# Kernel optimization log

Hardware: AMD Instinct MI355X
Metric: run time of the kernel (lower is better)

## Reference

```python
"""Two layers of a conditioned hybrid decoder trunk (Hymba-style parallel head groups).

Each layer (macaron, pre-RMSNorm, adaLN shift/scale/gate from the conditioning vector c):
  h = h + 1/2 * gate1 * SwiGLU_1(mod1(RMSNorm(h)))
  h = h + gate2 * W_out[ SGU_heads(P) || DilatedAttn_heads(P) ],  P = mod2(RMSNorm(h)) @ W_in
  h = h + 1/2 * gate3 * SwiGLU_2(mod3(RMSNorm(h)))
followed by one final RMSNorm.

Mixer A: chunked causal spatial gating unit (gMLP): u * (tril(W_s) v + b) inside 128-position chunks, 4 heads of 128 channels.
Mixer B: causal LongNet mixture of dilated sliding-window attentions, 8 heads of 64 with rotary; each head runs the
(window, dilation) patterns (128,1), (512,4), (2048,16) on residue-class subsequences (keys gathered by stride) and the
branch outputs are combined weighted by their softmax denominators.

Inputs: x (BATCH, SEQ, D_MODEL), c (BATCH, D_MODEL), per-layer stacked weights. Output: (BATCH, SEQ, D_MODEL).
"""
import math
import jax, jax.numpy as jnp
from jax import lax

D_MODEL = 1024
BATCH = 8
SEQ = 4096
DEPTH = 2

MIX_WIDTH = D_MODEL
SGU_WIDTH = MIX_WIDTH // 2
SGU_HEADS = 4
SGU_HEAD_DIM = SGU_WIDTH // SGU_HEADS
CHUNK = 128
ATT_WIDTH = MIX_WIDTH - SGU_WIDTH
ATT_HEADS = 8
ATT_HEAD_DIM = ATT_WIDTH // ATT_HEADS
DILATED_PATTERNS = ((128, 1), (512, 4), (2048, 16))
ATT_BLOCK = 128
ROPE_THETA = 10000.0
D_FF = 2816
IN_WIDTH = 2 * SGU_WIDTH + 3 * ATT_WIDTH
N_ADA = 9
EPS = 1e-6


def rmsnorm(x, g):
    xf = x.astype(jnp.float32)
    y = xf * lax.rsqrt(jnp.mean(xf * xf, axis=-1, keepdims=True) + EPS)
    return (y * g.astype(jnp.float32)).astype(x.dtype)


def modulate(h, shift, scale):
    return h * (1.0 + scale[:, None, :]) + shift[:, None, :]


def swiglu(y, w_gate, w_up, w_down):
    return (jax.nn.silu(y @ w_gate) * (y @ w_up)) @ w_down


def rope_tables(S, dh, dtype):
    inv = ROPE_THETA ** (-jnp.arange(0, dh, 2, dtype=jnp.float32) / dh)
    ang = jnp.arange(S, dtype=jnp.float32)[:, None] * inv[None, :]
    ang = jnp.concatenate([ang, ang], axis=-1)
    return jnp.cos(ang)[:, None, :].astype(dtype), jnp.sin(ang)[:, None, :].astype(dtype)


def apply_rope(t, cos, sin):
    half = t.shape[-1] // 2
    rot = jnp.concatenate([-t[..., half:], t[..., :half]], axis=-1)
    return t * cos + rot * sin


def spatial_gating(u, v, ln_g, ln_b, w_s, b_s):
    """Chunked causal gMLP spatial gating. u, v: (B,S,H,dh); w_s: (H,CHUNK,CHUNK); b_s: (H,CHUNK)."""
    B, S, H, dh = u.shape
    u = jax.nn.gelu(u)
    v = jax.nn.gelu(v)
    vf = v.astype(jnp.float32)
    mu = jnp.mean(vf, axis=-1, keepdims=True)
    var = jnp.mean(jnp.square(vf - mu), axis=-1, keepdims=True)
    vn = ((vf - mu) * lax.rsqrt(var + EPS)).astype(v.dtype) * ln_g + ln_b
    vc = vn.reshape(B, S // CHUNK, CHUNK, H, dh)
    causal = jnp.tril(jnp.ones((CHUNK, CHUNK), dtype=bool))
    ws = jnp.where(causal[None], w_s, jnp.zeros_like(w_s))
    z = jnp.einsum('hij,bnjhc->bnihc', ws, vc) + b_s.T[None, None, :, :, None]
    return u * z.reshape(B, S, H, dh)


def dilated_branch(q, k, v, window, dil):
    """Causal dilated sliding-window attention: query t attends t - i*dil, i = 0..window//dil.
    q,k,v: (B,S,H,dh). Returns output (B,S,H,dh) f32 and log-sum-exp (B,S,H) f32."""
    B, S, H, dh = q.shape
    n_back = window // dil
    span = dil * ATT_BLOCK
    S_pad = -(-S // span) * span
    L = S_pad // dil
    nb = L // ATT_BLOCK

    def to_blocks(t):
        t = jnp.pad(t, ((0, 0), (0, S_pad - S), (0, 0), (0, 0)))
        t = t.reshape(B, L, dil, H, dh).transpose(0, 2, 3, 1, 4)
        return t.reshape(B, dil, H, nb, ATT_BLOCK, dh)

    def with_prev(t):
        prev = jnp.concatenate([jnp.zeros_like(t[:, :, :, :1]), t[:, :, :, :-1]], axis=3)
        return jnp.concatenate([prev, t], axis=4)

    qb = to_blocks(q)
    kk = with_prev(to_blocks(k))
    vv = with_prev(to_blocks(v))
    s = jnp.einsum('brhnqd,brhnkd->brhnqk', qb, kk,
                   preferred_element_type=jnp.float32) * (1.0 / math.sqrt(dh))
    qi = jnp.arange(ATT_BLOCK)[:, None]
    ki = jnp.arange(2 * ATT_BLOCK)[None, :]
    diff = qi + ATT_BLOCK - ki
    band = (diff >= 0) & (diff <= n_back)
    valid = (jnp.arange(nb)[:, None, None] > 0) | (ki[None] >= ATT_BLOCK)
    mask = band[None] & valid
    s = jnp.where(mask, s, -jnp.inf)
    m = jnp.max(s, axis=-1, keepdims=True)
    p = jnp.exp(s - m)
    den = jnp.sum(p, axis=-1, keepdims=True)
    o = jnp.einsum('brhnqk,brhnkd->brhnqd', p, vv.astype(jnp.float32)) / den
    lse = (m + jnp.log(den))[..., 0]
    o = o.reshape(B, dil, H, L, dh).transpose(0, 3, 1, 2, 4).reshape(B, S_pad, H, dh)[:, :S]
    lse = lse.reshape(B, dil, H, L).transpose(0, 3, 1, 2).reshape(B, S_pad, H)[:, :S]
    return o, lse


def dilated_mixture(q, k, v):
    outs, lses = [], []
    for window, dil in DILATED_PATTERNS:
        o, lse = dilated_branch(q, k, v, window, dil)
        outs.append(o)
        lses.append(lse)
    w = jax.nn.softmax(jnp.stack(lses, axis=0), axis=0)
    o = jnp.sum(w[..., None] * jnp.stack(outs, axis=0), axis=0)
    return o.astype(q.dtype)


def setup_inputs(seed: int = 0) -> dict:
    key = jax.random.key(seed)
    ks = jax.random.split(key, 20)
    f32 = jnp.float32
    nrm = lambda k, shape, scale: jax.random.normal(k, shape, f32) * scale
    return {
        "x": nrm(ks[0], (BATCH, SEQ, D_MODEL), 1.0),
        "c": nrm(ks[1], (BATCH, D_MODEL), 1.0),
        "ada_w": nrm(ks[2], (DEPTH, D_MODEL, N_ADA * D_MODEL), D_MODEL ** -0.5),
        "ada_b": nrm(ks[3], (DEPTH, N_ADA * D_MODEL), 0.02),
        "norm_g": 1.0 + nrm(ks[4], (DEPTH, 3, D_MODEL), 0.02),
        "ffn1_wg": nrm(ks[5], (DEPTH, D_MODEL, D_FF), D_MODEL ** -0.5),
        "ffn1_wu": nrm(ks[6], (DEPTH, D_MODEL, D_FF), D_MODEL ** -0.5),
        "ffn1_wd": nrm(ks[7], (DEPTH, D_FF, D_MODEL), D_FF ** -0.5),
        "ffn2_wg": nrm(ks[8], (DEPTH, D_MODEL, D_FF), D_MODEL ** -0.5),
        "ffn2_wu": nrm(ks[9], (DEPTH, D_MODEL, D_FF), D_MODEL ** -0.5),
        "ffn2_wd": nrm(ks[10], (DEPTH, D_FF, D_MODEL), D_FF ** -0.5),
        "w_in": nrm(ks[11], (DEPTH, D_MODEL, IN_WIDTH), D_MODEL ** -0.5),
        "sgu_ln_g": 1.0 + nrm(ks[12], (DEPTH, SGU_HEADS, SGU_HEAD_DIM), 0.02),
        "sgu_ln_b": nrm(ks[13], (DEPTH, SGU_HEADS, SGU_HEAD_DIM), 0.02),
        "sgu_w": nrm(ks[14], (DEPTH, SGU_HEADS, CHUNK, CHUNK), CHUNK ** -0.5),
        "sgu_b": 1.0 + nrm(ks[15], (DEPTH, SGU_HEADS, CHUNK), 0.02),
        "w_out": nrm(ks[16], (DEPTH, MIX_WIDTH, D_MODEL), MIX_WIDTH ** -0.5),
        "final_g": 1.0 + nrm(ks[17], (D_MODEL,), 0.02),
    }


def reference(x, c, ada_w, ada_b, norm_g, ffn1_wg, ffn1_wu, ffn1_wd, ffn2_wg, ffn2_wu, ffn2_wd,
              w_in, sgu_ln_g, sgu_ln_b, sgu_w, sgu_b, w_out, final_g):
    B, S, D = x.shape
    cos, sin = rope_tables(S, ATT_HEAD_DIM, x.dtype)
    c_act = jax.nn.silu(c)
    h = x
    for l in range(DEPTH):
        mod = c_act @ ada_w[l] + ada_b[l]
        sh1, sc1, g1, sh2, sc2, g2, sh3, sc3, g3 = jnp.split(mod, N_ADA, axis=-1)

        y = modulate(rmsnorm(h, norm_g[l, 0]), sh1, sc1)
        h = h + 0.5 * g1[:, None, :] * swiglu(y, ffn1_wg[l], ffn1_wu[l], ffn1_wd[l])

        y = modulate(rmsnorm(h, norm_g[l, 1]), sh2, sc2)
        proj = y @ w_in[l]
        u_a, v_a, q_b, k_b, v_b = jnp.split(
            proj, [SGU_WIDTH, 2 * SGU_WIDTH, 2 * SGU_WIDTH + ATT_WIDTH, 2 * SGU_WIDTH + 2 * ATT_WIDTH], axis=-1)
        u_a = u_a.reshape(B, S, SGU_HEADS, SGU_HEAD_DIM)
        v_a = v_a.reshape(B, S, SGU_HEADS, SGU_HEAD_DIM)
        out_a = spatial_gating(u_a, v_a, sgu_ln_g[l], sgu_ln_b[l], sgu_w[l], sgu_b[l])
        q_b = apply_rope(q_b.reshape(B, S, ATT_HEADS, ATT_HEAD_DIM), cos, sin)
        k_b = apply_rope(k_b.reshape(B, S, ATT_HEADS, ATT_HEAD_DIM), cos, sin)
        v_b = v_b.reshape(B, S, ATT_HEADS, ATT_HEAD_DIM)
        out_b = dilated_mixture(q_b, k_b, v_b)
        mixed = jnp.concatenate([out_a.reshape(B, S, SGU_WIDTH), out_b.reshape(B, S, ATT_WIDTH)], axis=-1)
        h = h + g2[:, None, :] * (mixed @ w_out[l])

        y = modulate(rmsnorm(h, norm_g[l, 2]), sh3, sc3)
        h = h + 0.5 * g3[:, None, :] * swiglu(y, ffn2_wg[l], ffn2_wu[l], ffn2_wd[l])
    return rmsnorm(h, final_g)
```

## Files before the change

kernel.hip:

```cpp
#include <hip/hip_runtime.h>
#include <hip/hip_cooperative_groups.h>
#include <cstdio>
namespace cg = cooperative_groups;

#define LAS __attribute__((address_space(3)))
#define DI __device__ __forceinline__
typedef unsigned short bf16_t;
typedef short bf16x8 __attribute__((ext_vector_type(8)));
typedef short s16x4 __attribute__((ext_vector_type(4)));
typedef float f32x4 __attribute__((ext_vector_type(4)));
typedef float f32x2 __attribute__((ext_vector_type(2)));
typedef float f32x16 __attribute__((ext_vector_type(16)));
typedef unsigned u32x4 __attribute__((ext_vector_type(4)));
typedef unsigned u32x2 __attribute__((ext_vector_type(2)));

constexpr int DM = 1024, NB = 8, SEQ = 4096, MTOK = NB * SEQ, FF = 2816, INW = 2560, NADA = 9;
constexpr int NTHR = 512;
constexpr float EPS = 1e-6f;

constexpr size_t SZ_UP = (size_t)2 * FF * DM * 2;
constexpr size_t SZ_DN = (size_t)DM * FF * 2;
constexpr size_t SZ_IN = (size_t)INW * DM * 2;
constexpr size_t SZ_OUT = (size_t)DM * DM * 2;
constexpr size_t WS_UP = 0;
constexpr size_t WS_DN = WS_UP + 4 * SZ_UP;
constexpr size_t WS_IN = WS_DN + 4 * SZ_DN;
constexpr size_t WS_OUT = WS_IN + 2 * SZ_IN;
constexpr size_t WS_SGUW = WS_OUT + 2 * SZ_OUT;
constexpr size_t WS_MOD = WS_SGUW + (size_t)2 * 4 * 128 * 128 * 2;
constexpr size_t WS_ROPE = WS_MOD + (size_t)2 * 8 * 9216 * 4;
constexpr size_t WS_Y = WS_ROPE + (size_t)4096 * 32 * 8;
constexpr size_t WS_PG = WS_Y + (size_t)MTOK * DM * 2;
constexpr size_t WS_BAR = WS_PG + (size_t)MTOK * FF * 2;
constexpr size_t WS_END = WS_BAR + 16384;

struct Params {
    const float *x, *c, *ada_w, *ada_b, *norm_g, *f1g, *f1u, *f1d, *f2g, *f2u, *f2d, *w_in, *sgu_ln_g, *sgu_ln_b, *sgu_w, *sgu_b, *w_out, *final_g;
    float* out; unsigned char* ws;
};

DI int launder_v(int x) { asm volatile("" : "+v"(x)); return x; }
template <class T> DI T* launder_p(T* q) { asm volatile("" : "+s"(q)); return q; }
DI float bf2f(unsigned short v) { return __uint_as_float((unsigned)v << 16); }
DI unsigned short f2bf(float f) { unsigned u = __float_as_uint(f); u += 0x7fffu + ((u >> 16) & 1u); return (unsigned short)(u >> 16); }
DI unsigned cvt_pk_bf16(float lo, float hi) { unsigned r; asm("v_cvt_pk_bf16_f32 %0, %1, %2" : "=v"(r) : "v"(lo), "v"(hi)); return r; }
DI float fast_exp2(float x) { return __builtin_amdgcn_exp2f(x); }
DI float fast_rcp(float x) { return __builtin_amdgcn_rcpf(x); }
DI float silu_f(float x) { return x * fast_rcp(1.0f + fast_exp2(-1.4426950409f * x)); }
DI float gelu_tanh_f(float x) { const float t = 0.7978845608f * (x + 0.044715f * x * x * x); return x * fast_rcp(1.0f + fast_exp2(-2.8853900818f * t)); }

namespace pg8 {
constexpr int BM = 256, BK = 64, HALF = 128, HTB = HALF * BK * 2, STAGE_BYTES = 8 * HTB, NXCD = 8, WGM = 8;
DI int lds_byte(int r, int c) { const int st = (r >> 4) * 2 + (c >> 5), rr = r & 15, cc = c & 31, ob = rr * 64 + cc * 2; return st * 1024 + (ob ^ (((ob >> 9) & 1) << 5)); }
DI void stage_rc(int b, int& R, int& C) { const int st = b / 1024, sb = b % 1024, swz = sb ^ (((sb >> 9) & 1) << 5); R = (st >> 1) * 16 + swz / 64; C = (st & 1) * 32 + (swz % 64) / 2; }
DI int perm32(int rho) { const int n = rho >> 4, i = rho & 15; return 8 * (i >> 2) + 4 * n + (i & 3); }
struct Unit { int pm, pn; };
struct Gemm { const bf16_t* A; const bf16_t* Bt; int M, N, K; };
struct StaticOrder {
    int nM, nN, nwg, G, c;
    DI void init(int M, int N, int G_, int c_) { nM = M / BM; nN = N / BM; nwg = nM * nN; G = G_; c = c_; }
    DI bool next(int i, Unit& u) const {
        const long L = (long)i * G + c; if (L >= nwg) return false;
        int wgid = (int)L; { const int q = nwg / NXCD, r = nwg % NXCD, xcd = wgid % NXCD, off = wgid / NXCD; wgid = (xcd < r ? xcd * (q + 1) : r * (q + 1) + (xcd - r) * q) + off; }
        const int nig = WGM * nN, gid = wgid / nig, fm = gid * WGM, gsz = (nM - fm) < WGM ? (nM - fm) : WGM;
        u.pm = fm + ((wgid % nig) % gsz); u.pn = (wgid % nig) / gsz; return true;
    }
};

template <class Epi>
DI void gemm_phase(LAS unsigned char* lds, const Gemm g, const StaticOrder& S, const Epi& E) {
    const int tid = launder_v(threadIdx.x), wid = __builtin_amdgcn_readfirstlane(tid >> 6), lane = tid & 63, wr = wid >> 2, wc = wid & 3, fr = lane & 15, fq = lane >> 4;
    const int K = g.K, nt = K / BK;
    unsigned voffA[2], voffB[2];
#pragma unroll
    for (int i = 0; i < 2; ++i) { int R, C; stage_rc(tid * 16 + i * 8192, R, C); const int Rb = Epi::PERM ? ((R & ~31) + perm32(R & 31)) : R;
// ... 58 lines not shown
            PG8_STAGE(PG8_SB(1, 1), b3 + hstep, voffB);
            PG8_WAIT_V(6); PG8_BAR; PG8_MMA(1, 1, At, B1); PG8_BAR;
        }
        E(acc, cur, wr, wc, fr, fq);
        if (!has_next) break;
#pragma unroll
        for (int a = 0; a < 2; ++a)
#pragma unroll
            for (int b = 0; b < 2; ++b)
#pragma unroll
                for (int m = 0; m < 4; ++m)
#pragma unroll
                    for (int n = 0; n < 2; ++n) acc[a][b][m][n] = (f32x4){0.f, 0.f, 0.f, 0.f};
        cur = nxt; cA = nA; cB = nB; ++ui;
    }
    PG8_WAIT_V(0);
    if (wr == 0) PG8_BAR;
    PG8_BAR;
#undef PG8_SA
#undef PG8_SB
#undef PG8_STAGE
#undef PG8_LDA
#undef PG8_LDB
#undef PG8_MMA
#undef PG8_WAIT_V
#undef PG8_WAIT_L
#undef PG8_BAR
#undef PG8_SCHED
}
}

struct EpiSwiglu {
    static constexpr bool PERM = true;
    bf16_t* G;
    DI void operator()(const f32x4 (&acc)[2][2][4][2], const pg8::Unit& u, int wr, int wc, int fr, int fq) const {
        const int row0 = u.pm * 256 + wr * 64 + fr, col0 = u.pn * 128 + wc * 32 + 8 * fq;
#pragma unroll
        for (int ai = 0; ai < 2; ++ai)
#pragma unroll
            for (int m = 0; m < 4; ++m) {
                bf16_t* rowp = G + (size_t)(row0 + ai * 128 + m * 16) * FF + col0;
                const f32x4 g0 = acc[ai][0][m][0], g1 = acc[ai][0][m][1], u0 = acc[ai][1][m][0], u1 = acc[ai][1][m][1];
                u32x4 w;
                w.x = cvt_pk_bf16(silu_f(g0[0]) * u0[0], silu_f(g0[1]) * u0[1]); w.y = cvt_pk_bf16(silu_f(g0[2]) * u0[2], silu_f(g0[3]) * u0[3]);
                w.z = cvt_pk_bf16(silu_f(g1[0]) * u1[0], silu_f(g1[1]) * u1[1]); w.w = cvt_pk_bf16(silu_f(g1[2]) * u1[2], silu_f(g1[3]) * u1[3]);
                *(u32x4*)rowp = w;
            }
    }
};
struct EpiResid {
    static constexpr bool PERM = false;
    const float* hin; float* hout; const float* gate; float gscale;
    DI void operator()(const f32x4 (&acc)[2][2][4][2], const pg8::Unit& u, int wr, int wc, int fr, int fq) const {
        const int row0 = u.pm * 256 + wr * 64 + fr, col0 = u.pn * 256 + wc * 32 + 4 * fq, b = (u.pm * 256) / SEQ;
        f32x4 gv[2][2];
#pragma unroll
        for (int bj = 0; bj < 2; ++bj)
#pragma unroll
            for (int n = 0; n < 2; ++n) gv[bj][n] = *(const f32x4*)(gate + (size_t)b * (NADA * DM) + col0 + bj * 128 + n * 16) * gscale;
#pragma unroll
        for (int ai = 0; ai < 2; ++ai)
#pragma unroll
            for (int m = 0; m < 4; ++m) {
                const size_t off = (size_t)(row0 + ai * 128 + m * 16) * DM + col0;
#pragma unroll
                for (int bj = 0; bj < 2; ++bj)
#pragma unroll
                    for (int n = 0; n < 2; ++n) {
                        const f32x4 hv = *(const f32x4*)(hin + off + bj * 128 + n * 16);
                        *(f32x4*)(hout + off + bj * 128 + n * 16) = hv + gv[bj][n] * acc[ai][bj][m][n];
                    }
            }
    }
};
struct EpiIn {
    static constexpr bool PERM = true;
    bf16_t* P; const float* rope;
    DI void operator()(const f32x4 (&acc)[2][2][4][2], const pg8::Unit& u, int wr, int wc, int fr, int fq) const {
        const int row0 = u.pm * 256 + wr * 64 + fr, col0 = u.pn * 256 + wc * 32 + 8 * fq, kind = u.pn >> 1;
        const int i0 = 16 * (wc & 1) + 4 * fq;
        const float qs = (kind == 2) ? 0.125f * 1.4426950409f : 1.0f;
#pragma unroll
        for (int ai = 0; ai < 2; ++ai)
#pragma unroll
            for (int m = 0; m < 4; ++m) {
                const int row = row0 + ai * 128 + m * 16, pos = row & (SEQ - 1);
                bf16_t* rowp = P + (size_t)row * INW + col0;
                f32x4 cs0 = {1.f, 0.f, 1.f, 0.f}, cs1 = {1.f, 0.f, 1.f, 0.f};
                if (kind == 2 || kind == 3) { const f32x4* rp = (const f32x4*)(rope + ((size_t)pos * 32 + i0) * 2); cs0 = rp[0]; cs1 = rp[1]; }
#pragma unroll
                for (int bj = 0; bj < 2; ++bj) {
                    f32x4 v0 = acc[ai][bj][m][0], v1 = acc[ai][bj][m][1];
                    if (kind <= 1) {
#pragma unroll
                        for (int j = 0; j < 4; ++j) { v0[j] = gelu_tanh_f(v0[j]); v1[j] = gelu_tanh_f(v1[j]); }
                    } else if (kind <= 3) {
                        const float c[4] = {cs0[0], cs0[2], cs1[0], cs1[2]}, s[4] = {cs0[1], cs0[3], cs1[1], cs1[3]};
#pragma unroll
                        for (int j = 0; j < 4; ++j) { const float x1 = v0[j], x2 = v1[j]; v0[j] = (x1 * c[j] - x2 * s[j]) * qs; v1[j] = (x2 * c[j] + x1 * s[j]) * qs; }
                    }
                    u32x4 w; w.x = cvt_pk_bf16(v0[0], v0[1]); w.y = cvt_pk_bf16(v0[2], v0[3]); w.z = cvt_pk_bf16(v1[0], v1[1]); w.w = cvt_pk_bf16(v1[2], v1[3]);
                    *(u32x4*)(rowp + bj * 128) = w;
                }
            }
    }
};

DI void tr_tile(const float* src, int ld_src, int srccol0, int k0, bf16_t* dst, int ld_dst, int n0, bool rperm, LAS float* tile, int tid) {
#pragma unroll
    for (int i = 0; i < 2; ++i) {
        const int idx = tid + i * NTHR, row = idx >> 4, c4 = idx & 15;
        const f32x4 v = *(const f32x4*)(src + (size_t)(k0 + row) * ld_src + srccol0 + c4 * 4);
        LAS float* t = tile + row * 65 + c4 * 4; t[0] = v[0]; t[1] = v[1]; t[2] = v[2]; t[3] = v[3];
    }
    __syncthreads();
    const int p = tid >> 3, kc = (tid & 7) * 8;
    const int pp = rperm ? (4 * (p >> 3) + (p & 3) + 32 * ((p >> 2) & 1)) : p;
    float v[8];
#pragma unroll
    for (int j = 0; j < 8; ++j) v[j] = tile[(kc + j) * 65 + pp];
    u32x4 w; w.x = cvt_pk_bf16(v[0], v[1]); w.y = cvt_pk_bf16(v[2], v[3]); w.z = cvt_pk_bf16(v[4], v[5]); w.w = cvt_pk_bf16(v[6], v[7]);
    *(u32x4*)(dst + (size_t)(n0 + p) * ld_dst + k0 + kc) = w;
    __syncthreads();
}

constexpr int IT_MOD = 288;
constexpr int IT_ROPE = 256, IT_SGUW = 256;
constexpr int T_UP = 88 * 16, T_DN = 16 * 44, T_IN = 40 * 16, T_OUT = 16 * 16;
constexpr int IT_UP0 = IT_MOD + IT_ROPE + IT_SGUW, IT_DN0 = IT_UP0 + 4 * T_UP, IT_IN0 = IT_DN0 + 4 * T_DN, IT_OUT0 = IT_IN0 + 2 * T_IN, IT_END = IT_OUT0 + 2 * T_OUT;

DI void prelude_phase(const Params& p, LAS unsigned char* lds, int tid) {
    unsigned char* ws = p.ws;
    for (int it = blockIdx.x; it < IT_END; it += gridDim.x) {
        if (it < IT_MOD) {
            const int l = it / 144, cb = it % 144;
            LAS float* s = (LAS float*)lds; LAS float* red = (LAS float*)(lds + 32768);
            for (int i = tid; i < NB * DM; i += NTHR) s[i] = silu_f(p.c[i]);
// ... 23 lines not shown
            const float inv = exp2f(-(float)i * (13.287712379549449f / 32.0f));
            const float ang = (float)pos * inv;
            const double rev = (double)ang * 0.15915494309189535;
            const float fr = (float)(rev - floor(rev));
            f32x2 cs; cs.x = __builtin_amdgcn_cosf(fr); cs.y = __builtin_amdgcn_sinf(fr);
            ((f32x2*)(ws + WS_ROPE))[idx] = cs;
        } else if (it < IT_UP0) {
            const int idx = (it - IT_MOD - IT_ROPE) * NTHR + tid, j = idx & 127, i = (idx >> 7) & 127;
            ((bf16_t*)(ws + WS_SGUW))[idx] = (j <= i) ? f2bf(p.sgu_w[idx]) : (bf16_t)0;
        } else if (it < IT_DN0) {
            const int r = it - IT_UP0, lf = r / T_UP, t = r % T_UP, nb = t >> 4, kb = t & 15, l = lf >> 1, f = lf & 1;
            const int n0 = nb * 64, tl = n0 >> 8, half = (n0 >> 7) & 1, j0 = n0 & 127;
            const float* src = (f ? (half ? p.f2u : p.f2g) : (half ? p.f1u : p.f1g)) + (size_t)l * DM * FF;
            tr_tile(src, FF, tl * 128 + j0, kb * 64, (bf16_t*)(ws + WS_UP + (size_t)lf * SZ_UP), DM, n0, false, (LAS float*)lds, tid);
        } else if (it < IT_IN0) {
            const int r = it - IT_DN0, lf = r / T_DN, t = r % T_DN, nb = t / 44, kb = t % 44, l = lf >> 1, f = lf & 1;
            const float* src = (f ? p.f2d : p.f1d) + (size_t)l * FF * DM;
            tr_tile(src, DM, nb * 64, kb * 64, (bf16_t*)(ws + WS_DN + (size_t)lf * SZ_DN), FF, nb * 64, false, (LAS float*)lds, tid);
        } else if (it < IT_OUT0) {
            const int r = it - IT_IN0, l = r / T_IN, t = r % T_IN, nb = t >> 4, kb = t & 15, n0 = nb * 64;
            tr_tile(p.w_in + (size_t)l * DM * INW, INW, n0, kb * 64, (bf16_t*)(ws + WS_IN + (size_t)l * SZ_IN), DM, n0, (n0 >= 1024 && n0 < 2048), (LAS float*)lds, tid);
        } else {
            const int r = it - IT_OUT0, l = r / T_OUT, t = r % T_OUT, nb = t >> 4, kb = t & 15;
            tr_tile(p.w_out + (size_t)l * DM * DM, DM, nb * 64, kb * 64, (bf16_t*)(ws + WS_OUT + (size_t)l * SZ_OUT), DM, nb * 64, false, (LAS float*)lds, tid);
        }
    }
}

DI float wave_sum(float v) {
#pragma unroll
    for (int o = 32; o >= 1; o >>= 1) v += __shfl_xor(v, o);
    return v;
}
DI void norm_phase(const float* h, const float* g, const float* sh, const float* sc, bf16_t* y, int tid) {
    tid = launder_v(tid);
    const int wave = tid >> 6, lane = tid & 63;
    for (int row = blockIdx.x * 8 + wave; row < MTOK; row += gridDim.x * 8) {
        const int b = row / SEQ;
        const float* hp = h + (size_t)row * DM;
        f32x4 v[4]; float ss = 0.f;
#pragma unroll
        for (int i = 0; i < 4; ++i) { v[i] = *(const f32x4*)(hp + i * 256 + lane * 4); ss += v[i][0] * v[i][0] + v[i][1] * v[i][1] + v[i][2] * v[i][2] + v[i][3] * v[i][3]; }
        ss = wave_sum(ss);
        const float rstd = rsqrtf(ss * (1.0f / DM) + EPS);
#pragma unroll
        for (int i = 0; i < 4; ++i) {
            const int col = i * 256 + lane * 4;
            const f32x4 gv = *(const f32x4*)(g + col), sv = *(const f32x4*)(sc + (size_t)b * (NADA * DM) + col), hv = *(const f32x4*)(sh + (size_t)b * (NADA * DM) + col);
            float o[4];
#pragma unroll
            for (int j = 0; j < 4; ++j) o[j] = v[i][j] * rstd * gv[j] * (1.0f + sv[j]) + hv[j];
            u32x2 w; w.x = cvt_pk_bf16(o[0], o[1]); w.y = cvt_pk_bf16(o[2], o[3]);
            *(u32x2*)(y + (size_t)row * DM + col) = w;
        }
    }
}
DI void final_norm_phase(float* h, const float* g, int tid) {
    const int wave = tid >> 6, lane = tid & 63;
    for (int row = blockIdx.x * 8 + wave; row < MTOK; row += gridDim.x * 8) {
        float* hp = h + (size_t)row * DM;
        f32x4 v[4]; float ss = 0.f;
#pragma unroll
        for (int i = 0; i < 4; ++i) { v[i] = *(const f32x4*)(hp + i * 256 + lane * 4); ss += v[i][0] * v[i][0] + v[i][1] * v[i][1] + v[i][2] * v[i][2] + v[i][3] * v[i][3]; }
        ss = wave_sum(ss);
        const float rstd = rsqrtf(ss * (1.0f / DM) + EPS);
#pragma unroll
        for (int i = 0; i < 4; ++i) { const int col = i * 256 + lane * 4; const f32x4 gv = *(const f32x4*)(g + col); *(f32x4*)(hp + col) = v[i] * rstd * gv; }
    }
}

#define MFMA32(a, b, c) __builtin_amdgcn_mfma_f32_32x32x16_bf16((a), (b), (c), 0, 0, 0)
DI bf16x8 pack8(const f32x16& x, int s) {
    u32x4 p; p.x = cvt_pk_bf16(x[8 * s], x[8 * s + 1]); p.y = cvt_pk_bf16(x[8 * s + 2], x[8 * s + 3]); p.z = cvt_pk_bf16(x[8 * s + 4], x[8 * s + 5]); p.w = cvt_pk_bf16(x[8 * s + 6], x[8 * s + 7]);
    return __builtin_bit_cast(bf16x8, p);
}

DI void sgu_item(const Params& p, int l, int item, LAS unsigned char* lds, int tid) {
    tid = launder_v(tid); unsigned char* wsl = launder_p(p.ws);
    const bf16_t* P = (const bf16_t*)(wsl + WS_PG); bf16_t* mixed = (bf16_t*)(wsl + WS_Y);
    const int b = item >> 7, rem = item & 127, chunk = rem >> 2, hh = rem & 3;
    const size_t T0 = (size_t)b * SEQ + chunk * 128;
    {
        const int j = tid >> 2, qd = tid & 3;
        const bf16_t* vp = P + (T0 + j) * INW + 512 + 128 * hh + 32 * qd;
        float v[32];
#pragma unroll
        for (int i = 0; i < 4; ++i) { const u32x4 w = *(const u32x4*)(vp + 8 * i);
#pragma unroll
            for (int k = 0; k < 4; ++k) { v[8 * i + 2 * k] = __uint_as_float(w[k] << 16); v[8 * i + 2 * k + 1] = __uint_as_float(w[k] & 0xffff0000u); } }
        float sum = 0.f;
#pragma unroll
        for (int i = 0; i < 32; ++i) sum += v[i];
        sum += __shfl_xor(sum, 1); sum += __shfl_xor(sum, 2);
        const float mu = sum * (1.0f / 128.0f);
        float sq = 0.f;
#pragma unroll
        for (int i = 0; i < 32; ++i) { const float d = v[i] - mu; sq += d * d; }
        sq += __shfl_xor(sq, 1); sq += __shfl_xor(sq, 2);
        const float rstd = rsqrtf(sq * (1.0f / 128.0f) + EPS);
        const float* lg = p.sgu_ln_g + ((size_t)l * 4 + hh) * 128 + 32 * qd; const float* lb = p.sgu_ln_b + ((size_t)l * 4 + hh) * 128 + 32 * qd;
#pragma unroll
        for (int i = 0; i < 32; ++i) { const float o = (v[i] - mu) * rstd * lg[i] + lb[i]; *(LAS bf16_t*)(lds + (32 * qd + i) * 272 + j * 2) = f2bf(o); }
    }
    __syncthreads();
    {
        const int wave = __builtin_amdgcn_readfirstlane(tid >> 6), lane = tid & 63, r = lane & 31, h = lane >> 5;
        const int c0 = 32 * (wave & 3);
        const bf16_t* Wsb = (const bf16_t*)(wsl + WS_SGUW) + ((size_t)l * 4 + hh) * 128 * 128;
#pragma unroll
        for (int q = 0; q < 2; ++q) {
            const int itile = (wave < 4) ? (q ? 3 : 0) : (q ? 2 : 1), i0 = 32 * itile;
            f32x16 acc;
#pragma unroll
            for (int i = 0; i < 16; ++i) acc[i] = 0.f;
            const bf16_t* wrow = Wsb + (size_t)(i0 + r) * 128 + 8 * h;
            const LAS unsigned char* arow = lds + (c0 + r) * 272 + 16 * h;
            for (int ks = 0; ks < 2 * (itile + 1); ++ks) {
                const bf16x8 af = *(const LAS bf16x8*)(arow + ks * 32);
                const bf16x8 bfr = *(const bf16x8*)(wrow + ks * 16);
                acc = MFMA32(af, bfr, acc);
            }
            const float bs = p.sgu_b[((size_t)l * 4 + hh) * 128 + i0 + r];
            const size_t tok = T0 + i0 + r;
#pragma unroll
            for (int g = 0; g < 4; ++g) {
                const int c = c0 + 8 * g + 4 * h;
                const u32x2 uw = *(const u32x2*)(P + tok * INW + 128 * hh + c);
                const float u0 = __uint_as_float(uw.x << 16), u1 = __uint_as_float(uw.x & 0xffff0000u), u2 = __uint_as_float(uw.y << 16), u3 = __uint_as_float(uw.y & 0xffff0000u);
                u32x2 w; w.x = cvt_pk_bf16(u0 * (acc[4 * g] + bs), u1 * (acc[4 * g + 1] + bs)); w.y = cvt_pk_bf16(u2 * (acc[4 * g + 2] + bs), u3 * (acc[4 * g + 3] + bs));
                *(u32x2*)(mixed + tok * DM + 128 * hh + c) = w;
            }
        }
    }
    __syncthreads();
}

constexpr int AT_OPITCH = 136, AT_LSE_OFF = 512 * AT_OPITCH, AT_V_OFF = AT_LSE_OFF + 2048, AT_VPITCH = 144, AT_VBYTES = 32 * AT_VPITCH;
DI void attn_item(const Params& p, int item, LAS unsigned char* lds, int tid) {
    tid = launder_v(tid); unsigned char* wsl = launder_p(p.ws);
    const bf16_t* P = (const bf16_t*)(wsl + WS_PG); bf16_t* mixed = (bf16_t*)(wsl + WS_Y);
    const int wave = __builtin_amdgcn_readfirstlane(tid >> 6), lane = tid & 63, r = lane & 31, h = lane >> 5;
    const int xcd = item & 7, li = item >> 3, bh = (li >> 3) * 8 + xcd, sp = li & 7, b = bh >> 3, hd = bh & 7;
    const bf16_t* Pb = P + (size_t)b * SEQ * INW;
    LAS unsigned char* Ost = lds; LAS float* Lse = (LAS float*)(lds + AT_LSE_OFF); LAS unsigned char* Vst = lds + AT_V_OFF + wave * AT_VBYTES;
    const int vkey = lane >> 1, vhalf = lane & 1;
    const int trq = (lane >> 2) & 3, trp = lane & 3, dhalf = (lane >> 4) & 1;
    const LAS unsigned char* trbase = Vst + (4 * h + trq) * AT_VPITCH + 32 * dhalf + 8 * trp;
    for (int br = 0; br < 3; ++br) {
        const int ldil = 2 * br, dil = 1 << ldil;
        for (int tk = wave; tk < 16; tk += 8) {
            const int res = tk & (dil - 1), qtl = tk >> ldil;
            const int Pq0 = ((sp * 512) >> ldil) + 32 * qtl;
            bf16x8 qf[4];
            { const bf16_t* qp = Pb + (size_t)(res + dil * (Pq0 + r)) * INW + 1024 + 64 * hd + 32 * h;
#pragma unroll
              for (int s = 0; s < 4; ++s) qf[s] = *(const bf16x8*)(qp + 8 * s); }
            f32x16 o0, o1;
#pragma unroll
            for (int i = 0; i < 16; ++i) { o0[i] = 0.f; o1[i] = 0.f; }
            float m = -INFINITY, lsum = 0.f;
            const int kt0 = (Pq0 >= 128) ? -4 : -(Pq0 >> 5);
            bf16x8 kf[4]; u32x4 vr[4];
            { const int P0 = Pq0 + 32 * kt0;
              const bf16_t* kp = Pb + (size_t)(res + dil * (P0 + r)) * INW + 1536 + 64 * hd + 32 * h;
              const bf16_t* vp = Pb + (size_t)(res + dil * (P0 + vkey)) * INW + 2048 + 64 * hd + 32 * vhalf;
#pragma unroll
              for (int s = 0; s < 4; ++s) { kf[s] = *(const bf16x8*)(kp + 8 * s); vr[s] = *(const u32x4*)(vp + 8 * s); } }
            for (int kt = kt0; kt <= 0; ++kt) {
                bf16x8 kn[4]; u32x4 vn[4];
                { const int P0 = Pq0 + 32 * (kt < 0 ? kt + 1 : kt);
                  const bf16_t* kp = Pb + (size_t)(res + dil * (P0 + r)) * INW + 1536 + 64 * hd + 32 * h;
                  const bf16_t* vp = Pb + (size_t)(res + dil * (P0 + vkey)) * INW + 2048 + 64 * hd + 32 * vhalf;
#pragma unroll
// ... 112 lines not shown
        const unsigned gen = old / nloc;
        if (old + 1u == (gen + 1u) * nloc) {
            __builtin_amdgcn_fence(__ATOMIC_RELEASE, "agent");
            asm volatile("s_waitcnt vmcnt(0)" ::: "memory");
            const unsigned og = xb_add(&bar[XB_TOP], 1u);
            const unsigned tg = og / nx;
            if (og + 1u == (tg + 1u) * nx) xb_add(&bar[XB_TOPGEN], 1u);
            else XB_SPIN(xb_ld(&bar[XB_TOPGEN]) == tg, bar);
            __builtin_amdgcn_fence(__ATOMIC_ACQUIRE, "agent");
            xb_add(&bar[XB_XGEN(b.x)], 1u);
            asm volatile("s_waitcnt vmcnt(0)" ::: "memory");
        } else {
            XB_SPIN(xb_ld(&bar[XB_XGEN(b.x)]) == gen, bar);
            __builtin_amdgcn_fence(__ATOMIC_ACQUIRE, "agent");
            asm volatile("s_waitcnt vmcnt(0)" ::: "memory");
        }
    }
    __syncthreads();
}

__global__ void __launch_bounds__(NTHR, 2) fwd_megakernel(Params p) {
    extern __shared__ __attribute__((aligned(16))) unsigned char smem[];
    LAS unsigned char* lds = (LAS unsigned char*)smem;
    cg::grid_group grid = cg::this_grid();
    const int tid = threadIdx.x;
    unsigned char* ws = p.ws;
    volatile LAS unsigned* bst = (volatile LAS unsigned*)(lds + 131072);
    if (tid < 4) bst[tid] = 0u;
    __syncthreads();
    const XcdBarrier xbar = xcd_barrier_post((unsigned*)(ws + WS_BAR), bst);

    prelude_phase(p, lds, tid);
    grid.sync();

    for (int l = 0; l < 2; ++l) {
        for (int sb = 0; sb < 3; ++sb) {
            ws = launder_p(ws);
            const float* modl = (const float*)(ws + WS_MOD) + (size_t)l * 8 * (NADA * DM);
            bf16_t* Y = (bf16_t*)(ws + WS_Y); bf16_t* PG = (bf16_t*)(ws + WS_PG);
            const float* hin = (l == 0 && sb == 0) ? p.x : p.out;
            norm_phase(hin, p.norm_g + ((size_t)l * 3 + sb) * DM, modl + (3 * sb) * DM, modl + (3 * sb + 1) * DM, Y, tid);
            xcd_barrier(xbar);
            const bf16_t* A2; const bf16_t* B2; int K2; float gsc;
            if (sb != 1) {
                const int lf = l * 2 + (sb >> 1);
                pg8::Gemm g{Y, (const bf16_t*)(ws + WS_UP + (size_t)lf * SZ_UP), MTOK, 2 * FF, DM};
                pg8::StaticOrder S; S.init(MTOK, 2 * FF, (int)gridDim.x, (int)blockIdx.x);
                EpiSwiglu E{PG};
                pg8::gemm_phase<EpiSwiglu>(lds, g, S, E);
                xcd_barrier(xbar);
                A2 = PG; B2 = (const bf16_t*)(ws + WS_DN + (size_t)lf * SZ_DN); K2 = FF; gsc = 0.5f;
            } else {
                pg8::Gemm g{Y, (const bf16_t*)(ws + WS_IN + (size_t)l * SZ_IN), MTOK, INW, DM};
                pg8::StaticOrder S; S.init(MTOK, INW, (int)gridDim.x, (int)blockIdx.x);
                EpiIn E{PG, (const float*)(ws + WS_ROPE)};
                pg8::gemm_phase<EpiIn>(lds, g, S, E);
                xcd_barrier(xbar);
                for (int it = blockIdx.x; it < 1024; it += gridDim.x) sgu_item(p, l, it, lds, tid);
                for (int it = blockIdx.x; it < 512; it += gridDim.x) attn_item(p, it, lds, tid);
                xcd_barrier(xbar);
                A2 = Y; B2 = (const bf16_t*)(ws + WS_OUT + (size_t)l * SZ_OUT); K2 = DM; gsc = 1.0f;
            }
            {
                pg8::Gemm g{A2, B2, MTOK, DM, K2};
                pg8::StaticOrder S; S.init(MTOK, DM, (int)gridDim.x, (int)blockIdx.x);
                EpiResid E{hin, p.out, modl + (3 * sb + 2) * DM, gsc};
                pg8::gemm_phase<EpiResid>(lds, g, S, E);
                xcd_barrier(xbar);
            }
        }
    }
    final_norm_phase(p.out, p.final_g, tid);
}

constexpr int LDS_BYTES = 131072 + 16;
extern "C" void kernel_launch(void* const* d_in, const int* in_sizes, int n_in, void* d_out, int out_size, void* d_ws, size_t ws_size, hipStream_t stream) {
    static int grid_blocks = 0;
    if (!grid_blocks) {
        int dev = 0, cus = 0, per_cu = 0;
        hipGetDevice(&dev);
        hipDeviceGetAttribute(&cus, hipDeviceAttributeMultiprocessorCount, dev);
        hipFuncSetAttribute((const void*)fwd_megakernel, hipFuncAttributeMaxDynamicSharedMemorySize, LDS_BYTES);
        hipOccupancyMaxActiveBlocksPerMultiprocessor(&per_cu, (const void*)fwd_megakernel, NTHR, LDS_BYTES);
        if (per_cu < 1) per_cu = 1;
        grid_blocks = cus * per_cu;
        if (ws_size < WS_END) fprintf(stderr, "kernel_launch: workspace too small (%zu < %zu)\n", ws_size, (size_t)WS_END);
    }
    Params p{};
    p.x = (const float*)d_in[0]; p.c = (const float*)d_in[1]; p.ada_w = (const float*)d_in[2]; p.ada_b = (const float*)d_in[3]; p.norm_g = (const float*)d_in[4];
    p.f1g = (const float*)d_in[5]; p.f1u = (const float*)d_in[6]; p.f1d = (const float*)d_in[7]; p.f2g = (const float*)d_in[8]; p.f2u = (const float*)d_in[9]; p.f2d = (const float*)d_in[10];
    p.w_in = (const float*)d_in[11]; p.sgu_ln_g = (const float*)d_in[12]; p.sgu_ln_b = (const float*)d_in[13]; p.sgu_w = (const float*)d_in[14]; p.sgu_b = (const float*)d_in[15];
    p.w_out = (const float*)d_in[16]; p.final_g = (const float*)d_in[17];
    p.out = (float*)d_out; p.ws = (unsigned char*)d_ws;
    (void)hipMemsetAsync((unsigned char*)d_ws + WS_BAR, 0, 16384, stream);
    void* args[] = {&p};
    hipError_t e = hipLaunchCooperativeKernel((const void*)fwd_megakernel, dim3(grid_blocks), dim3(NTHR), args, LDS_BYTES, stream);
    if (e != hipSuccess) fprintf(stderr, "cooperative launch failed: %s (grid %d)\n", hipGetErrorString(e), grid_blocks);
}
```

Before: 3.634 ms.

## Fuse RMSNorm into GEMM epilogues via row sum-of-squares and precomputed shift biases

Removes the separate norm phase and its grid barrier before each sub-block. The residual epilogue now writes the next modulated input (h*g*(1+scale), unnormalised) and atomically accumulates per-row sums of squares. The following GEMM epilogue applies rstd and a precomputed per-batch bias (shift@W), which a new bias phase computes once. The mixer output moves to its own buffer so Y can be written while it is still live. This adds atomics, extra workspace and its zeroing, and a small precision change because rstd is applied after the bf16 matmul.

```diff
diff --git a/kernel.hip b/kernel.hip
--- a/kernel.hip
+++ b/kernel.hip
@@ -31,8 +31,13 @@
 constexpr size_t WS_ROPE = WS_MOD + (size_t)2 * 8 * 9216 * 4;
 constexpr size_t WS_Y = WS_ROPE + (size_t)4096 * 32 * 8;
 constexpr size_t WS_PG = WS_Y + (size_t)MTOK * DM * 2;
-constexpr size_t WS_BAR = WS_PG + (size_t)MTOK * FF * 2;
-constexpr size_t WS_END = WS_BAR + 16384;
+constexpr size_t WS_MIX = WS_PG + (size_t)MTOK * FF * 2;
+constexpr size_t WS_BUP = WS_MIX + (size_t)MTOK * DM * 2;
+constexpr size_t WS_BIN = WS_BUP + (size_t)4 * 8 * 2 * FF * 4;
+constexpr size_t WS_BAR = WS_BIN + (size_t)2 * 8 * INW * 4;
+constexpr size_t WS_SSQ = WS_BAR + 16384;
+constexpr size_t ZERO_BYTES = 16384 + (size_t)7 * MTOK * 4;
+constexpr size_t WS_END = WS_BAR + ZERO_BYTES;
 
 struct Params {
     const float *x, *c, *ada_w, *ada_b, *norm_g, *f1g, *f1u, *f1d, *f2g, *f2u, *f2d, *w_in, *sgu_ln_g, *sgu_ln_b, *sgu_w, *sgu_b, *w_out, *final_g;
@@ -40,7 +45,7 @@
 };
 
 DI int launder_v(int x) { asm volatile("" : "+v"(x)); return x; }
-template <class T> DI T* launder_p(T* q) { asm volatile("" : "+s"(q)); return q; }
+template <class T> DI T* launder_p(T* q) { size_t z = 0; asm volatile("" : "+s"(z)); return (T*)((unsigned char*)q + z); }
 DI float bf2f(unsigned short v) { return __uint_as_float((unsigned)v << 16); }
 DI unsigned short f2bf(float f) { unsigned u = __float_as_uint(f); u += 0x7fffu + ((u >> 16) & 1u); return (unsigned short)(u >> 16); }
 DI unsigned cvt_pk_bf16(float lo, float hi) { unsigned r; asm("v_cvt_pk_bf16_f32 %0, %1, %2" : "=v"(r) : "v"(lo), "v"(hi)); return r; }
@@ -165,15 +170,21 @@
 
 struct EpiSwiglu {
     static constexpr bool PERM = true;
-    bf16_t* G;
+    bf16_t* G; const float* ssq; const float* bias;
     DI void operator()(const f32x4 (&acc)[2][2][4][2], const pg8::Unit& u, int wr, int wc, int fr, int fq) const {
-        const int row0 = u.pm * 256 + wr * 64 + fr, col0 = u.pn * 128 + wc * 32 + 8 * fq;
+        const int row0 = u.pm * 256 + wr * 64 + fr, col0 = u.pn * 128 + wc * 32 + 8 * fq, b = (u.pm * 256) / SEQ;
+        const float* bp = bias + (size_t)b * (2 * FF) + u.pn * 256 + wc * 32 + 8 * fq;
+        const f32x4 bg0 = *(const f32x4*)bp, bg1 = *(const f32x4*)(bp + 4), bu0 = *(const f32x4*)(bp + 128), bu1 = *(const f32x4*)(bp + 132);
+        float sq[8];
+#pragma unroll
+        for (int i = 0; i < 8; ++i) sq[i] = ssq[row0 + (i >> 2) * 128 + (i & 3) * 16];
 #pragma unroll
         for (int ai = 0; ai < 2; ++ai)
 #pragma unroll
             for (int m = 0; m < 4; ++m) {
                 bf16_t* rowp = G + (size_t)(row0 + ai * 128 + m * 16) * FF + col0;
-                const f32x4 g0 = acc[ai][0][m][0], g1 = acc[ai][0][m][1], u0 = acc[ai][1][m][0], u1 = acc[ai][1][m][1];
+                const float rstd = rsqrtf(sq[ai * 4 + m] * (1.0f / DM) + EPS);
+                const f32x4 g0 = acc[ai][0][m][0] * rstd + bg0, g1 = acc[ai][0][m][1] * rstd + bg1, u0 = acc[ai][1][m][0] * rstd + bu0, u1 = acc[ai][1][m][1] * rstd + bu1;
                 u32x4 w;
                 w.x = cvt_pk_bf16(silu_f(g0[0]) * u0[0], silu_f(g0[1]) * u0[1]); w.y = cvt_pk_bf16(silu_f(g0[2]) * u0[2], silu_f(g0[3]) * u0[3]);
                 w.z = cvt_pk_bf16(silu_f(g1[0]) * u1[0], silu_f(g1[1]) * u1[1]); w.w = cvt_pk_bf16(silu_f(g1[2]) * u1[2], silu_f(g1[3]) * u1[3]);
@@ -183,59 +194,98 @@
 };
 struct EpiResid {
     static constexpr bool PERM = false;
-    const float* hin; float* hout; const float* gate; float gscale;
+    const float* hin; float* hout; const float* gate;
+    bf16_t* ynext; float* ssqn; const float* gnext; const float* scnext;
+    float gscale, pad_;
     DI void operator()(const f32x4 (&acc)[2][2][4][2], const pg8::Unit& u, int wr, int wc, int fr, int fq) const {
         const int row0 = u.pm * 256 + wr * 64 + fr, col0 = u.pn * 256 + wc * 32 + 4 * fq, b = (u.pm * 256) / SEQ;
-        f32x4 gv[2][2];
+        const bool has_y = ynext != nullptr;
+        f32x4 gv[2][2], gm[2][2];
 #pragma unroll
         for (int bj = 0; bj < 2; ++bj)
 #pragma unroll
-            for (int n = 0; n < 2; ++n) gv[bj][n] = *(const f32x4*)(gate + (size_t)b * (NADA * DM) + col0 + bj * 128 + n * 16) * gscale;
-#pragma unroll
-        for (int ai = 0; ai < 2; ++ai)
-#pragma unroll
-            for (int m = 0; m < 4; ++m) {
-                const size_t off = (size_t)(row0 + ai * 128 + m * 16) * DM + col0;
+            for (int n = 0; n < 2; ++n) {
+                gv[bj][n] = *(const f32x4*)(gate + (size_t)b * (NADA * DM) + col0 + bj * 128 + n * 16) * gscale;
+                gm[bj][n] = *(const f32x4*)(gnext + col0 + bj * 128 + n * 16) * (*(const f32x4*)(scnext + (size_t)b * (NADA * DM) + col0 + bj * 128 + n * 16) + 1.0f);
+            }
+        f32x4 hv[2][2];
+        { const size_t off = (size_t)row0 * DM + col0;
+#pragma unroll
+          for (int bj = 0; bj < 2; ++bj)
+#pragma unroll
+              for (int n = 0; n < 2; ++n) hv[bj][n] = *(const f32x4*)(hin + off + bj * 128 + n * 16); }
+#pragma unroll
+        for (int it = 0; it < 8; ++it) {
+            const int ai = it >> 2, m = it & 3;
+            const size_t off = (size_t)(row0 + ai * 128 + m * 16) * DM + col0;
+            f32x4 hn2[2][2];
+            if (it < 7) { const size_t off2 = (size_t)(row0 + ((it + 1) >> 2) * 128 + ((it + 1) & 3) * 16) * DM + col0;
 #pragma unroll
                 for (int bj = 0; bj < 2; ++bj)
 #pragma unroll
-                    for (int n = 0; n < 2; ++n) {
-                        const f32x4 hv = *(const f32x4*)(hin + off + bj * 128 + n * 16);
-                        *(f32x4*)(hout + off + bj * 128 + n * 16) = hv + gv[bj][n] * acc[ai][bj][m][n];
-                    }
-            }
+                    for (int n = 0; n < 2; ++n) hn2[bj][n] = *(const f32x4*)(hin + off2 + bj * 128 + n * 16); }
+            __builtin_amdgcn_sched_barrier(0);
+            float rs = 0.f;
+#pragma unroll
+            for (int bj = 0; bj < 2; ++bj)
+#pragma unroll
+                for (int n = 0; n < 2; ++n) {
+                    const f32x4 hn = hv[bj][n] + gv[bj][n] * acc[ai][bj][m][n];
+                    *(f32x4*)(hout + off + bj * 128 + n * 16) = hn;
+                    rs += hn[0] * hn[0] + hn[1] * hn[1] + hn[2] * hn[2] + hn[3] * hn[3];
+                    if (has_y) { const f32x4 a = hn * gm[bj][n]; u32x2 w; w.x = cvt_pk_bf16(a[0], a[1]); w.y = cvt_pk_bf16(a[2], a[3]); *(u32x2*)(ynext + off + bj * 128 + n * 16) = w; }
+                }
+            rs += __shfl_xor(rs, 16); rs += __shfl_xor(rs, 32);
+            if (fq == 0) (void)__hip_atomic_fetch_add(ssqn + row0 + ai * 128 + m * 16, rs, __ATOMIC_RELAXED, __HIP_MEMORY_SCOPE_AGENT);
+            if (it < 7) {
+#pragma unroll
+                for (int bj = 0; bj < 2; ++bj)
+#pragma unroll
+                    for (int n = 0; n < 2; ++n) hv[bj][n] = hn2[bj][n]; }
+        }
     }
 };
 struct EpiIn {
     static constexpr bool PERM = true;
-    bf16_t* P; const float* rope;
+    bf16_t* P; const float* rope; const float* ssq; const float* bias;
     DI void operator()(const f32x4 (&acc)[2][2][4][2], const pg8::Unit& u, int wr, int wc, int fr, int fq) const {
-        const int row0 = u.pm * 256 + wr * 64 + fr, col0 = u.pn * 256 + wc * 32 + 8 * fq, kind = u.pn >> 1;
+        const int row0 = u.pm * 256 + wr * 64 + fr, col0 = u.pn * 256 + wc * 32 + 8 * fq, kind = u.pn >> 1, b = (u.pm * 256) / SEQ;
         const int i0 = 16 * (wc & 1) + 4 * fq;
+        const bool is_rope = (kind == 2 || kind == 3);
+        const float* bp = bias + (size_t)b * INW + col0;
+        const f32x4 bv00 = *(const f32x4*)bp, bv01 = *(const f32x4*)(bp + 4), bv10 = *(const f32x4*)(bp + 128), bv11 = *(const f32x4*)(bp + 132);
+        float sq[8];
+#pragma unroll
+        for (int i = 0; i < 8; ++i) sq[i] = ssq[row0 + (i >> 2) * 128 + (i & 3) * 16];
         const float qs = (kind == 2) ? 0.125f * 1.4426950409f : 1.0f;
-#pragma unroll
-        for (int ai = 0; ai < 2; ++ai)
-#pragma unroll
-            for (int m = 0; m < 4; ++m) {
-                const int row = row0 + ai * 128 + m * 16, pos = row & (SEQ - 1);
-                bf16_t* rowp = P + (size_t)row * INW + col0;
-                f32x4 cs0 = {1.f, 0.f, 1.f, 0.f}, cs1 = {1.f, 0.f, 1.f, 0.f};
-                if (kind == 2 || kind == 3) { const f32x4* rp = (const f32x4*)(rope + ((size_t)pos * 32 + i0) * 2); cs0 = rp[0]; cs1 = rp[1]; }
-#pragma unroll
-                for (int bj = 0; bj < 2; ++bj) {
-                    f32x4 v0 = acc[ai][bj][m][0], v1 = acc[ai][bj][m][1];
-                    if (kind <= 1) {
-#pragma unroll
-                        for (int j = 0; j < 4; ++j) { v0[j] = gelu_tanh_f(v0[j]); v1[j] = gelu_tanh_f(v1[j]); }
-                    } else if (kind <= 3) {
-                        const float c[4] = {cs0[0], cs0[2], cs1[0], cs1[2]}, s[4] = {cs0[1], cs0[3], cs1[1], cs1[3]};
-#pragma unroll
-                        for (int j = 0; j < 4; ++j) { const float x1 = v0[j], x2 = v1[j]; v0[j] = (x1 * c[j] - x2 * s[j]) * qs; v1[j] = (x2 * c[j] + x1 * s[j]) * qs; }
-                    }
-                    u32x4 w; w.x = cvt_pk_bf16(v0[0], v0[1]); w.y = cvt_pk_bf16(v0[2], v0[3]); w.z = cvt_pk_bf16(v1[0], v1[1]); w.w = cvt_pk_bf16(v1[2], v1[3]);
-                    *(u32x4*)(rowp + bj * 128) = w;
+        f32x4 cs0 = {1.f, 0.f, 1.f, 0.f}, cs1 = {1.f, 0.f, 1.f, 0.f};
+        if (is_rope) { const f32x4* rp = (const f32x4*)(rope + ((size_t)(row0 & (SEQ - 1)) * 32 + i0) * 2); cs0 = rp[0]; cs1 = rp[1]; }
+#pragma unroll
+        for (int it = 0; it < 8; ++it) {
+            const int ai = it >> 2, m = it & 3;
+            const int row = row0 + ai * 128 + m * 16;
+            bf16_t* rowp = P + (size_t)row * INW + col0;
+            const float rstd = rsqrtf(sq[it] * (1.0f / DM) + EPS);
+            f32x4 cn0 = cs0, cn1 = cs1;
+            if (is_rope && it < 7) { const int row2 = row0 + ((it + 1) >> 2) * 128 + ((it + 1) & 3) * 16;
+                const f32x4* rp = (const f32x4*)(rope + ((size_t)(row2 & (SEQ - 1)) * 32 + i0) * 2); cn0 = rp[0]; cn1 = rp[1]; }
+            __builtin_amdgcn_sched_barrier(0);
+#pragma unroll
+            for (int bj = 0; bj < 2; ++bj) {
+                f32x4 v0 = acc[ai][bj][m][0] * rstd + (bj ? bv10 : bv00), v1 = acc[ai][bj][m][1] * rstd + (bj ? bv11 : bv01);
+                if (kind <= 1) {
+#pragma unroll
+                    for (int j = 0; j < 4; ++j) { v0[j] = gelu_tanh_f(v0[j]); v1[j] = gelu_tanh_f(v1[j]); }
+                } else if (kind <= 3) {
+#pragma unroll
+                    for (int j = 0; j < 4; ++j) { const float cj = (j < 2 ? cs0 : cs1)[(j & 1) * 2], sj = (j < 2 ? cs0 : cs1)[(j & 1) * 2 + 1];
+                        const float x1 = v0[j], x2 = v1[j]; v0[j] = (x1 * cj - x2 * sj) * qs; v1[j] = (x2 * cj + x1 * sj) * qs; }
                 }
-            }
+                u32x4 w; w.x = cvt_pk_bf16(v0[0], v0[1]); w.y = cvt_pk_bf16(v0[2], v0[3]); w.z = cvt_pk_bf16(v1[0], v1[1]); w.w = cvt_pk_bf16(v1[2], v1[3]);
+                *(u32x4*)(rowp + bj * 128) = w;
+            }
+            cs0 = cn0; cs1 = cn1;
+        }
     }
 };
 
@@ -325,7 +375,7 @@
     for (int o = 32; o >= 1; o >>= 1) v += __shfl_xor(v, o);
     return v;
 }
-DI void norm_phase(const float* h, const float* g, const float* sh, const float* sc, bf16_t* y, int tid) {
+DI void norm0_phase(const float* h, const float* g, const float* sc, bf16_t* y, float* ssq, int tid) {
     tid = launder_v(tid);
     const int wave = tid >> 6, lane = tid & 63;
     for (int row = blockIdx.x * 8 + wave; row < MTOK; row += gridDim.x * 8) {
@@ -335,30 +385,53 @@
 #pragma unroll
         for (int i = 0; i < 4; ++i) { v[i] = *(const f32x4*)(hp + i * 256 + lane * 4); ss += v[i][0] * v[i][0] + v[i][1] * v[i][1] + v[i][2] * v[i][2] + v[i][3] * v[i][3]; }
         ss = wave_sum(ss);
-        const float rstd = rsqrtf(ss * (1.0f / DM) + EPS);
+        if (lane == 0) ssq[row] = ss;
 #pragma unroll
         for (int i = 0; i < 4; ++i) {
             const int col = i * 256 + lane * 4;
-            const f32x4 gv = *(const f32x4*)(g + col), sv = *(const f32x4*)(sc + (size_t)b * (NADA * DM) + col), hv = *(const f32x4*)(sh + (size_t)b * (NADA * DM) + col);
-            float o[4];
-#pragma unroll
-            for (int j = 0; j < 4; ++j) o[j] = v[i][j] * rstd * gv[j] * (1.0f + sv[j]) + hv[j];
+            const f32x4 gv = *(const f32x4*)(g + col), sv = *(const f32x4*)(sc + (size_t)b * (NADA * DM) + col);
+            const f32x4 o = v[i] * gv * (sv + 1.0f);
             u32x2 w; w.x = cvt_pk_bf16(o[0], o[1]); w.y = cvt_pk_bf16(o[2], o[3]);
             *(u32x2*)(y + (size_t)row * DM + col) = w;
         }
     }
 }
-DI void final_norm_phase(float* h, const float* g, int tid) {
+DI void bias_phase(unsigned char* ws, int tid) {
+    tid = launder_v(tid);
+    const int wave = tid >> 6, lane = tid & 63;
+    const float* mod = (const float*)(ws + WS_MOD);
+    for (int ri = blockIdx.x * 8 + wave; ri < 4 * 2 * FF + 2 * INW; ri += gridDim.x * 8) {
+        const bf16_t* bt; const float* sh; float* outp; int bstride;
+        if (ri < 4 * 2 * FF) { const int lf = ri / (2 * FF), n = ri % (2 * FF), l = lf >> 1, sb = (lf & 1) * 2;
+            bt = (const bf16_t*)(ws + WS_UP + (size_t)lf * SZ_UP) + (size_t)n * DM; sh = mod + (size_t)l * 8 * (NADA * DM) + (3 * sb) * DM;
+            outp = (float*)(ws + WS_BUP) + (size_t)lf * 8 * (2 * FF) + n; bstride = 2 * FF;
+        } else { const int r2 = ri - 4 * 2 * FF, l = r2 / INW, n = r2 % INW;
+            bt = (const bf16_t*)(ws + WS_IN + (size_t)l * SZ_IN) + (size_t)n * DM; sh = mod + (size_t)l * 8 * (NADA * DM) + 3 * DM;
+            outp = (float*)(ws + WS_BIN) + (size_t)l * 8 * INW + n; bstride = INW; }
+        float w[16];
+#pragma unroll
+        for (int i = 0; i < 2; ++i) { const u32x4 q = *(const u32x4*)(bt + lane * 16 + 8 * i);
+#pragma unroll
+            for (int k = 0; k < 4; ++k) { w[8 * i + 2 * k] = __uint_as_float(q[k] << 16); w[8 * i + 2 * k + 1] = __uint_as_float(q[k] & 0xffff0000u); } }
+        float res = 0.f;
+#pragma unroll
+        for (int b = 0; b < 8; ++b) {
+            float d = 0.f;
+#pragma unroll
+            for (int i = 0; i < 4; ++i) { const f32x4 sv = *(const f32x4*)(sh + (size_t)b * (NADA * DM) + lane * 16 + 4 * i); d += sv[0] * w[4 * i] + sv[1] * w[4 * i + 1] + sv[2] * w[4 * i + 2] + sv[3] * w[4 * i + 3]; }
+            d = wave_sum(d);
+            res = (lane == b) ? d : res;
+        }
+        if (lane < 8) outp[(size_t)lane * bstride] = res;
+    }
+}
+DI void final_norm_phase(float* h, const float* g, const float* ssq, int tid) {
     const int wave = tid >> 6, lane = tid & 63;
     for (int row = blockIdx.x * 8 + wave; row < MTOK; row += gridDim.x * 8) {
         float* hp = h + (size_t)row * DM;
-        f32x4 v[4]; float ss = 0.f;
-#pragma unroll
-        for (int i = 0; i < 4; ++i) { v[i] = *(const f32x4*)(hp + i * 256 + lane * 4); ss += v[i][0] * v[i][0] + v[i][1] * v[i][1] + v[i][2] * v[i][2] + v[i][3] * v[i][3]; }
-        ss = wave_sum(ss);
-        const float rstd = rsqrtf(ss * (1.0f / DM) + EPS);
-#pragma unroll
-        for (int i = 0; i < 4; ++i) { const int col = i * 256 + lane * 4; const f32x4 gv = *(const f32x4*)(g + col); *(f32x4*)(hp + col) = v[i] * rstd * gv; }
+        const float rstd = rsqrtf(ssq[row] * (1.0f / DM) + EPS);
+#pragma unroll
+        for (int i = 0; i < 4; ++i) { const int col = i * 256 + lane * 4; const f32x4 gv = *(const f32x4*)(g + col); *(f32x4*)(hp + col) = *(const f32x4*)(hp + col) * rstd * gv; }
     }
 }
 
@@ -370,7 +443,7 @@
 
 DI void sgu_item(const Params& p, int l, int item, LAS unsigned char* lds, int tid) {
     tid = launder_v(tid); unsigned char* wsl = launder_p(p.ws);
-    const bf16_t* P = (const bf16_t*)(wsl + WS_PG); bf16_t* mixed = (bf16_t*)(wsl + WS_Y);
+    const bf16_t* P = (const bf16_t*)(wsl + WS_PG); bf16_t* mixed = (bf16_t*)(wsl + WS_MIX);
     const int b = item >> 7, rem = item & 127, chunk = rem >> 2, hh = rem & 3;
     const size_t T0 = (size_t)b * SEQ + chunk * 128;
     {
@@ -431,7 +504,7 @@
 constexpr int AT_OPITCH = 136, AT_LSE_OFF = 512 * AT_OPITCH, AT_V_OFF = AT_LSE_OFF + 2048, AT_VPITCH = 144, AT_VBYTES = 32 * AT_VPITCH;
 DI void attn_item(const Params& p, int item, LAS unsigned char* lds, int tid) {
     tid = launder_v(tid); unsigned char* wsl = launder_p(p.ws);
-    const bf16_t* P = (const bf16_t*)(wsl + WS_PG); bf16_t* mixed = (bf16_t*)(wsl + WS_Y);
+    const bf16_t* P = (const bf16_t*)(wsl + WS_PG); bf16_t* mixed = (bf16_t*)(wsl + WS_MIX);
     const int wave = __builtin_amdgcn_readfirstlane(tid >> 6), lane = tid & 63, r = lane & 31, h = lane >> 5;
     const int xcd = item & 7, li = item >> 3, bh = (li >> 3) * 8 + xcd, sp = li & 7, b = bh >> 3, hd = bh & 7;
     const bf16_t* Pb = P + (size_t)b * SEQ * INW;
@@ -610,45 +683,51 @@
 
     prelude_phase(p, lds, tid);
     grid.sync();
+    norm0_phase(p.x, p.norm_g, (const float*)(ws + WS_MOD) + DM, (bf16_t*)(ws + WS_Y), (float*)(ws + WS_SSQ), tid);
+    bias_phase(ws, tid);
+    xcd_barrier(xbar);
 
     for (int l = 0; l < 2; ++l) {
         for (int sb = 0; sb < 3; ++sb) {
             ws = launder_p(ws);
-            const float* modl = (const float*)(ws + WS_MOD) + (size_t)l * 8 * (NADA * DM);
+            const float* mod = (const float*)(ws + WS_MOD);
+            const float* modl = mod + (size_t)l * 8 * (NADA * DM);
             bf16_t* Y = (bf16_t*)(ws + WS_Y); bf16_t* PG = (bf16_t*)(ws + WS_PG);
-            const float* hin = (l == 0 && sb == 0) ? p.x : p.out;
-            norm_phase(hin, p.norm_g + ((size_t)l * 3 + sb) * DM, modl + (3 * sb) * DM, modl + (3 * sb + 1) * DM, Y, tid);
-            xcd_barrier(xbar);
+            const int slot = l * 3 + sb;
+            float* ssq = (float*)(ws + WS_SSQ);
+            const float* hin = (slot == 0) ? p.x : p.out;
             const bf16_t* A2; const bf16_t* B2; int K2; float gsc;
             if (sb != 1) {
                 const int lf = l * 2 + (sb >> 1);
                 pg8::Gemm g{Y, (const bf16_t*)(ws + WS_UP + (size_t)lf * SZ_UP), MTOK, 2 * FF, DM};
                 pg8::StaticOrder S; S.init(MTOK, 2 * FF, (int)gridDim.x, (int)blockIdx.x);
-                EpiSwiglu E{PG};
+                EpiSwiglu E{PG, ssq + (size_t)slot * MTOK, (const float*)(ws + WS_BUP) + (size_t)lf * 8 * (2 * FF)};
                 pg8::gemm_phase<EpiSwiglu>(lds, g, S, E);
                 xcd_barrier(xbar);
                 A2 = PG; B2 = (const bf16_t*)(ws + WS_DN + (size_t)lf * SZ_DN); K2 = FF; gsc = 0.5f;
             } else {
                 pg8::Gemm g{Y, (const bf16_t*)(ws + WS_IN + (size_t)l * SZ_IN), MTOK, INW, DM};
                 pg8::StaticOrder S; S.init(MTOK, INW, (int)gridDim.x, (int)blockIdx.x);
-                EpiIn E{PG, (const float*)(ws + WS_ROPE)};
+                EpiIn E{PG, (const float*)(ws + WS_ROPE), ssq + (size_t)slot * MTOK, (const float*)(ws + WS_BIN) + (size_t)l * 8 * INW};
                 pg8::gemm_phase<EpiIn>(lds, g, S, E);
                 xcd_barrier(xbar);
                 for (int it = blockIdx.x; it < 1024; it += gridDim.x) sgu_item(p, l, it, lds, tid);
                 for (int it = blockIdx.x; it < 512; it += gridDim.x) attn_item(p, it, lds, tid);
                 xcd_barrier(xbar);
-                A2 = Y; B2 = (const bf16_t*)(ws + WS_OUT + (size_t)l * SZ_OUT); K2 = DM; gsc = 1.0f;
+                A2 = (const bf16_t*)(ws + WS_MIX); B2 = (const bf16_t*)(ws + WS_OUT + (size_t)l * SZ_OUT); K2 = DM; gsc = 1.0f;
             }
             {
+                const int ns = slot + 1, nl = ns / 3, nsb = ns % 3;
                 pg8::Gemm g{A2, B2, MTOK, DM, K2};
                 pg8::StaticOrder S; S.init(MTOK, DM, (int)gridDim.x, (int)blockIdx.x);
-                EpiResid E{hin, p.out, modl + (3 * sb + 2) * DM, gsc};
+                EpiResid E{hin, p.out, modl + (3 * sb + 2) * DM, (ns < 6) ? Y : (bf16_t*)nullptr, ssq + (size_t)ns * MTOK,
+                           p.norm_g + (size_t)(ns < 6 ? ns : 0) * DM, mod + (size_t)(ns < 6 ? nl : 0) * 8 * (NADA * DM) + (3 * nsb + 1) * DM, gsc, 0.f};
                 pg8::gemm_phase<EpiResid>(lds, g, S, E);
                 xcd_barrier(xbar);
             }
         }
     }
-    final_norm_phase(p.out, p.final_g, tid);
+    final_norm_phase(p.out, p.final_g, (const float*)(ws + WS_SSQ) + (size_t)6 * MTOK, tid);
 }
 
 constexpr int LDS_BYTES = 131072 + 16;
@@ -670,7 +749,7 @@
     p.w_in = (const float*)d_in[11]; p.sgu_ln_g = (const float*)d_in[12]; p.sgu_ln_b = (const float*)d_in[13]; p.sgu_w = (const float*)d_in[14]; p.sgu_b = (const float*)d_in[15];
     p.w_out = (const float*)d_in[16]; p.final_g = (const float*)d_in[17];
     p.out = (float*)d_out; p.ws = (unsigned char*)d_ws;
-    (void)hipMemsetAsync((unsigned char*)d_ws + WS_BAR, 0, 16384, stream);
+    (void)hipMemsetAsync((unsigned char*)d_ws + WS_BAR, 0, ZERO_BYTES, stream);
     void* args[] = {&p};
     hipError_t e = hipLaunchCooperativeKernel((const void*)fwd_megakernel, dim3(grid_blocks), dim3(NTHR), args, LDS_BYTES, stream);
     if (e != hipSuccess) fprintf(stderr, "cooperative launch failed: %s (grid %d)\n", hipGetErrorString(e), grid_blocks);
```

Measured after the change: 3.502 ms. -3.6%, faster.
